# Kernel optimization log

Hardware: AMD Instinct MI355X
Metric: run time of the kernel (lower is better)

The kernel has to match this reference:

```python
import jax, jax.numpy as jnp
from jax import lax
import numpy as np

D_MODEL = 1024
BATCH = 32
SEQ = 2048
DEPTH = 1
DEC_BATCH = 16
DEC_SEQ = 16
PAST_LEN = 4096

CHUNK = 64
HEAD_DIM = 64
H_A = 8
H_B = 8
W_A = H_A * HEAD_DIM
W_B = H_B * HEAD_DIM
BAND_CHUNKS = 8
BAND_PAST = BAND_CHUNKS * CHUNK
BAND_LEN = BAND_PAST + CHUNK
MAX_REL = 128
Q_BLOCK = 128
PLE_DIM = 256
PEER_HEADS = 8
PEER_DK = 128
N_KEYS = 128
N_EXPERTS = N_KEYS * N_KEYS
PEER_TOPK = 16
PEER_TOKEN_BLOCK = 256
RMS_EPS = 1e-6
FORGET_BIAS_INIT = 3.0
IN_W = 3 * W_A + H_A + 3 * W_B + 2 * D_MODEL
IN_SPLITS = [int(s) for s in np.cumsum([W_A, W_A, W_A, H_A, W_B, W_B, W_B, D_MODEL])]


def rms_norm(x, g):
    xf = x.astype(jnp.float32)
    y = xf * lax.rsqrt(jnp.mean(xf * xf, axis=-1, keepdims=True) + RMS_EPS)
    return (y * g.astype(jnp.float32)).astype(x.dtype)


def mixer_projections(h, g_mix, w_in, b_f, qn_a, kn_a, qn_b, kn_b):
    B, T, _ = h.shape
    n1 = rms_norm(h, g_mix)
    z = n1 @ w_in
    qa, ka, va, fl, qb, kb, vb, ga, gb = jnp.split(z, IN_SPLITS, axis=-1)
    qa = rms_norm(qa.reshape(B, T, H_A, HEAD_DIM), qn_a)
    ka = rms_norm(ka.reshape(B, T, H_A, HEAD_DIM), kn_a)
    va = va.reshape(B, T, H_A, HEAD_DIM)
    qb = rms_norm(qb.reshape(B, T, H_B, HEAD_DIM), qn_b)
    kb = rms_norm(kb.reshape(B, T, H_B, HEAD_DIM), kn_b)
    vb = vb.reshape(B, T, H_B, HEAD_DIM)
    log_f = jax.nn.log_sigmoid(fl.astype(jnp.float32) + b_f.astype(jnp.float32))
    return qa, ka, va, log_f, qb, kb, vb, jax.nn.sigmoid(ga), jax.nn.sigmoid(gb)


def forgetting_attention_prompt(q, k, v, log_f):
    B, T, H, Dh = q.shape
    c = jnp.cumsum(log_f, axis=1)
    cT = c.transpose(0, 2, 1)
    nb = T // Q_BLOCK
    qb = q.reshape(B, nb, Q_BLOCK, H, Dh).transpose(1, 0, 2, 3, 4)
    cb = cT.reshape(B, H, nb, Q_BLOCK).transpose(2, 0, 1, 3)
    kpos = jnp.arange(T)
    scale = HEAD_DIM ** -0.5

    def block(args):
        i, qi, ci = args
        s = jnp.einsum('bqhd,bkhd->bhqk', qi, k).astype(jnp.float32) * scale
        s = s + ci[..., None] - cT[:, :, None, :]
        qpos = i * Q_BLOCK + jnp.arange(Q_BLOCK)
        s = jnp.where(kpos[None, :] <= qpos[:, None], s, -jnp.inf)
        p = jax.nn.softmax(s, axis=-1).astype(v.dtype)
        return jnp.einsum('bhqk,bkhd->bqhd', p, v)

    out = lax.map(block, (jnp.arange(nb), qb, cb))
    return out.transpose(1, 0, 2, 3, 4).reshape(B, T, H * Dh)


def forgetting_attention_sample(q, k_new, v_new, logf_new, k_cache, v_cache, logf_cache):
    B, n, H, Dh = q.shape
    P = k_cache.shape[1]
    k = jnp.concatenate([k_cache.astype(k_new.dtype), k_new], axis=1)
    v = jnp.concatenate([v_cache.astype(v_new.dtype), v_new], axis=1)
    c = jnp.cumsum(jnp.concatenate([logf_cache.astype(jnp.float32), logf_new], axis=1), axis=1)
    cT = c.transpose(0, 2, 1)
    s = jnp.einsum('bqhd,bkhd->bhqk', q, k).astype(jnp.float32) * (HEAD_DIM ** -0.5)
    s = s + cT[:, :, P:, None] - cT[:, :, None, :]
    mask = jnp.arange(P + n)[None, :] <= (P + jnp.arange(n))[:, None]
    s = jnp.where(mask, s, -jnp.inf)
    p = jax.nn.softmax(s, axis=-1).astype(v.dtype)
    return jnp.einsum('bhqk,bkhd->bqhd', p, v).reshape(B, n, H * Dh)


def rel_bias_lookup(rel_bias, rel):
    idx = jnp.clip(rel, -MAX_REL, MAX_REL) + MAX_REL
    return rel_bias[:, idx].astype(jnp.float32)


def chunk_band_prompt(q, k, v, rel_bias):
    B, T, H, Dh = q.shape
    nc = T // CHUNK
    kp = jnp.pad(k, ((0, 0), (BAND_PAST, 0), (0, 0), (0, 0)))
    vp = jnp.pad(v, ((0, 0), (BAND_PAST, 0), (0, 0), (0, 0)))
    qc = q.reshape(B, nc, CHUNK, H, Dh).transpose(1, 0, 2, 3, 4)
    i = jnp.arange(CHUNK)
    j = jnp.arange(BAND_LEN)
    bias = rel_bias_lookup(rel_bias, (j[None, :] - BAND_PAST) - i[:, None])
    scale = HEAD_DIM ** -0.5

    def chunk(args):
        c, qi = args
        kb = lax.dynamic_slice_in_dim(kp, c * CHUNK, BAND_LEN, axis=1)
        vb = lax.dynamic_slice_in_dim(vp, c * CHUNK, BAND_LEN, axis=1)
        s = jnp.einsum('bqhd,bkhd->bhqk', qi, kb).astype(jnp.float32) * scale + bias
        s = jnp.where(j >= BAND_PAST - c * CHUNK, s, -jnp.inf)
        p = jax.nn.softmax(s, axis=-1).astype(vb.dtype)
        return jnp.einsum('bhqk,bkhd->bqhd', p, vb)

    out = lax.map(chunk, (jnp.arange(nc), qc))
    return out.transpose(1, 0, 2, 3, 4).reshape(B, T, H * Dh)


def chunk_band_sample(q, k_new, v_new, k_cache, v_cache, rel_bias):
    B, n, H, Dh = q.shape
    L = k_cache.shape[1]
    k = jnp.concatenate([k_cache.astype(k_new.dtype), k_new], axis=1)
    v = jnp.concatenate([v_cache.astype(v_new.dtype), v_new], axis=1)
    i = jnp.arange(n)
    j = jnp.arange(L + n)
    bias = rel_bias_lookup(rel_bias, (j[None, :] - L) - i[:, None])
    s = jnp.einsum('bqhd,bkhd->bhqk', q, k).astype(jnp.float32) * (HEAD_DIM ** -0.5) + bias
    p = jax.nn.softmax(s, axis=-1).astype(v.dtype)
    return jnp.einsum('bhqk,bkhd->bqhd', p, v).reshape(B, n, H * Dh)


def peer_ffn(x, w_q, sub_keys, u, v):
    T, D = x.shape
    pad = (-T) % PEER_TOKEN_BLOCK
    xb = jnp.pad(x, ((0, pad), (0, 0))).reshape(-1, PEER_TOKEN_BLOCK, D)

    def block(xi):
        t = xi.shape[0]
        q = (xi @ w_q).reshape(t, PEER_HEADS, 2, PEER_DK // 2)
        s = jnp.einsum('thpc,hpnc->thpn', q, sub_keys).astype(jnp.float32)
        top_s, top_i = lax.top_k(s, PEER_TOPK)
        cand_s = (top_s[:, :, 0, :, None] + top_s[:, :, 1, None, :]).reshape(t, PEER_HEADS, PEER_TOPK * PEER_TOPK)
        cand_i = (top_i[:, :, 0, :, None] * N_KEYS + top_i[:, :, 1, None, :]).reshape(t, PEER_HEADS, PEER_TOPK * PEER_TOPK)
        best_s, pos = lax.top_k(cand_s, PEER_TOPK)
        idx = jnp.take_along_axis(cand_i, pos, axis=-1)
        g = jax.nn.softmax(best_s, axis=-1)
        hid = jax.nn.gelu(jnp.einsum('thkd,td->thk', u[idx], xi).astype(jnp.float32))
        wgt = (g * hid).astype(xi.dtype)
        return jnp.einsum('thk,thkd->td', wgt, v[idx])

    return lax.map(block, xb).reshape(-1, D)[:T]


def merge_and_channel(h, ya, yb, ga, gb, p_l, w_up_a, w_up_b, w_out, g_ffn, peer_wq, peer_subkeys,
                      peer_u, peer_v, g_ple, w_ple_gate, w_ple_proj):
    merged = ga * (ya @ w_up_a) + gb * (yb @ w_up_b)
    h = h + merged @ w_out
    B, T, D = h.shape
    n2 = rms_norm(h, g_ffn)
    h = h + peer_ffn(n2.reshape(B * T, D), peer_wq, peer_subkeys, peer_u, peer_v).reshape(B, T, D)
    gate = jax.nn.sigmoid(rms_norm(h, g_ple) @ w_ple_gate)
    return h + gate * (p_l @ w_ple_proj)


def setup_inputs(seed: int = 0) -> dict:
    key = jax.random.key(seed)
    ks = jax.random.split(key, 28)
    nrm = lambda k, shape, s=1.0: jax.random.normal(k, shape, jnp.float32) * s
    lb = min(BAND_PAST, PAST_LEN)
    return {
        "x_prompt": nrm(ks[0], (BATCH, SEQ, D_MODEL)),
        "x_sample": nrm(ks[1], (DEC_BATCH, DEC_SEQ, D_MODEL)),
        "cache_a_k": nrm(ks[2], (DEPTH, DEC_BATCH, PAST_LEN, H_A, HEAD_DIM)),
        "cache_a_v": nrm(ks[3], (DEPTH, DEC_BATCH, PAST_LEN, H_A, HEAD_DIM)),
        "cache_a_logf": jax.nn.log_sigmoid(nrm(ks[4], (DEPTH, DEC_BATCH, PAST_LEN, H_A)) + FORGET_BIAS_INIT),
        "cache_b_k": nrm(ks[5], (DEPTH, DEC_BATCH, lb, H_B, HEAD_DIM)),
        "cache_b_v": nrm(ks[6], (DEPTH, DEC_BATCH, lb, H_B, HEAD_DIM)),
        "p_prompt": nrm(ks[7], (DEPTH, BATCH, SEQ, PLE_DIM)),
        "p_sample": nrm(ks[8], (DEPTH, DEC_BATCH, DEC_SEQ, PLE_DIM)),
        "g_mix": 1.0 + nrm(ks[9], (DEPTH, D_MODEL), 0.02),
        "w_in": nrm(ks[10], (DEPTH, D_MODEL, IN_W), D_MODEL ** -0.5),
        "b_f": FORGET_BIAS_INIT + nrm(ks[11], (DEPTH, H_A), 0.1),
        "qn_a": 1.0 + nrm(ks[12], (DEPTH, HEAD_DIM), 0.02),
        "kn_a": 1.0 + nrm(ks[13], (DEPTH, HEAD_DIM), 0.02),
        "qn_b": 1.0 + nrm(ks[14], (DEPTH, HEAD_DIM), 0.02),
        "kn_b": 1.0 + nrm(ks[15], (DEPTH, HEAD_DIM), 0.02),
        "rel_bias_b": nrm(ks[16], (DEPTH, H_B, 2 * MAX_REL + 1), 0.1),
        "w_up_a": nrm(ks[17], (DEPTH, W_A, D_MODEL), W_A ** -0.5),
        "w_up_b": nrm(ks[18], (DEPTH, W_B, D_MODEL), W_B ** -0.5),
        "w_out": nrm(ks[19], (DEPTH, D_MODEL, D_MODEL), D_MODEL ** -0.5),
        "g_ffn": 1.0 + nrm(ks[20], (DEPTH, D_MODEL), 0.02),
        "peer_wq": nrm(ks[21], (DEPTH, D_MODEL, PEER_HEADS * PEER_DK), D_MODEL ** -0.5),
        "peer_subkeys": nrm(ks[22], (DEPTH, PEER_HEADS, 2, N_KEYS, PEER_DK // 2), (PEER_DK // 2) ** -0.5),
        "peer_u": nrm(ks[23], (DEPTH, N_EXPERTS, D_MODEL), D_MODEL ** -0.5),
        "peer_v": nrm(ks[24], (DEPTH, N_EXPERTS, D_MODEL), 0.25),
        "g_ple": 1.0 + nrm(ks[25], (DEPTH, D_MODEL), 0.02),
        "w_ple_gate": nrm(ks[26], (DEPTH, D_MODEL, D_MODEL), D_MODEL ** -0.5),
        "w_ple_proj": nrm(ks[27], (DEPTH, PLE_DIM, D_MODEL), PLE_DIM ** -0.5),
    }


def reference(x_prompt, x_sample, cache_a_k, cache_a_v, cache_a_logf, cache_b_k, cache_b_v, p_prompt, p_sample,
              g_mix, w_in, b_f, qn_a, kn_a, qn_b, kn_b, rel_bias_b, w_up_a, w_up_b, w_out, g_ffn,
              peer_wq, peer_subkeys, peer_u, peer_v, g_ple, w_ple_gate, w_ple_proj):
    hp, hs = x_prompt, x_sample
    akp, avp, afp, bkp, bvp = [], [], [], [], []
    aks, avs, afs, bks, bvs = [], [], [], [], []
    for l in range(DEPTH):
        proj = (g_mix[l], w_in[l], b_f[l], qn_a[l], kn_a[l], qn_b[l], kn_b[l])
        chan = (w_up_a[l], w_up_b[l], w_out[l], g_ffn[l], peer_wq[l], peer_subkeys[l], peer_u[l], peer_v[l],
                g_ple[l], w_ple_gate[l], w_ple_proj[l])
        qa, ka, va, lf, qb, kb, vb, ga, gb = mixer_projections(hp, *proj)
        ya = forgetting_attention_prompt(qa, ka, va, lf)
        yb = chunk_band_prompt(qb, kb, vb, rel_bias_b[l])
        hp = merge_and_channel(hp, ya, yb, ga, gb, p_prompt[l], *chan)
        akp.append(ka); avp.append(va); afp.append(lf)
        bkp.append(kb[:, -BAND_PAST:]); bvp.append(vb[:, -BAND_PAST:])
        qa, ka, va, lf, qb, kb, vb, ga, gb = mixer_projections(hs, *proj)
        ya = forgetting_attention_sample(qa, ka, va, lf, cache_a_k[l], cache_a_v[l], cache_a_logf[l])
        yb = chunk_band_sample(qb, kb, vb, cache_b_k[l], cache_b_v[l], rel_bias_b[l])
        hs = merge_and_channel(hs, ya, yb, ga, gb, p_sample[l], *chan)
        aks.append(ka); avs.append(va); afs.append(lf); bks.append(kb); bvs.append(vb)
    return (hp, hs,
            jnp.stack(akp), jnp.stack(avp), jnp.stack(afp), jnp.stack(bkp), jnp.stack(bvp),
# ... rest of the reference not shown
```

## Files before the change

kernel.hip:

```cpp
#include <hip/hip_runtime.h>
#include <hip/hip_cooperative_groups.h>
#include <cstdio>
namespace cg = cooperative_groups;

typedef unsigned short u16;
typedef unsigned int u32;
typedef short bf16x8 __attribute__((ext_vector_type(8)));
typedef short s16x4 __attribute__((ext_vector_type(4)));
typedef float f32x4 __attribute__((ext_vector_type(4)));
typedef unsigned int u32x4 __attribute__((ext_vector_type(4)));
typedef unsigned int u32x2 __attribute__((ext_vector_type(2)));
typedef __bf16 bf16x2_t __attribute__((ext_vector_type(2)));

#define DI __device__ __forceinline__
#define LAUNDER(x) asm volatile("" : "+v"(x))

constexpr int TP = 65536, TS = 256, TT = TP + TS;
constexpr float LOG2E = 1.4426950408889634f;
constexpr float EPS = 1e-6f;
constexpr float U_SCALE = 1024.f, V_SCALE = 128.f;

constexpr size_t O_AK_P = 67371008, O_AV_P = 100925440, O_AF_P = 134479872, O_BK_P = 135004160,
                 O_BV_P = 143392768, O_AK_S = 151781376, O_AV_S = 151912448, O_AF_S = 152043520,
                 O_BK_S = 152045568, O_BV_S = 152176640;
// ... 282 lines not shown
      if (u < U_PP) { conv_unit(P.p_p, (u16*)(ws + W_PB), (size_t)u * 4096, nullptr); continue; }
      u -= U_PP;
      conv_unit(P.p_s, (u16*)(ws + W_PB) + (size_t)TP * 256, (size_t)u * 4096, nullptr);
    }
  }
  {
    float* wfl = (float*)smem;
    __syncthreads();
    for (int i = tid; i < 8192; i += 256) {
      int k = i >> 3, h = i & 7;
      wfl[h * 1024 + k] = P.g_mix[k] * P.w_in[(size_t)k * 5128 + 1536 + h];
    }
    __syncthreads();
    u16* XB = (u16*)(ws + W_XB);
    float* RS1 = (float*)(ws + W_RS1);
    for (int t = blockIdx.x * 4 + w; t < TT; t += gridDim.x * 4) {
      const float* xr = t < TP ? P.x_p + (size_t)t * 1024 : P.x_s + (size_t)(t - TP) * 1024;
      f32x4 v[4];
#pragma unroll
      for (int i = 0; i < 4; i++) v[i] = *(const f32x4*)(xr + i * 256 + lane * 4);
      float ss = 0.f;
#pragma unroll
      for (int i = 0; i < 4; i++) ss += v[i][0] * v[i][0] + v[i][1] * v[i][1] + v[i][2] * v[i][2] + v[i][3] * v[i][3];
      float dots[8];
#pragma unroll
      for (int h = 0; h < 8; h++) {
        float d = 0.f;
#pragma unroll
        for (int i = 0; i < 4; i++) {
          f32x4 wv = *(const f32x4*)(wfl + h * 1024 + i * 256 + lane * 4);
          d += v[i][0] * wv[0] + v[i][1] * wv[1] + v[i][2] * wv[2] + v[i][3] * wv[3];
        }
        dots[h] = d;
      }
      ss = wave_sum(ss);
#pragma unroll
      for (int h = 0; h < 8; h++) dots[h] = wave_sum(dots[h]);
      float rs = rsqrtf(ss * (1.f / 1024.f) + EPS);
#pragma unroll
      for (int i = 0; i < 4; i++)
        *(u32x2*)(XB + (size_t)t * 1024 + i * 256 + lane * 4) = (u32x2){pack2(v[i][0], v[i][1]), pack2(v[i][2], v[i][3])};
      if (lane == 0) RS1[t] = rs;
      float myd = dots[0];
#pragma unroll
      for (int h = 1; h < 8; h++) myd = (lane == h) ? dots[h] : myd;
      if (lane < 8) {
        float z = rs * myd + P.b_f[lane];
        float lf = fminf(z, 0.f) - log1pf(expf(-fabsf(z)));
        float* o = t < TP ? P.out + O_AF_P + (size_t)t * 8 : P.out + O_AF_S + (size_t)(t - TP) * 8;
        o[lane] = lf;
      }
    }
  }
}

DI void phase1_scans(const Params& P) {
  const int lane = threadIdx.x & 63;
  const int gw = blockIdx.x * 4 + (threadIdx.x >> 6), nw = gridDim.x * 4;
  float* CUMP = (float*)(P.ws + W_CUMP);
  float* CUMS = (float*)(P.ws + W_CUMS);
  for (int row = gw; row < 384; row += nw) {
    float carry = 0.f;
    if (row < 256) {
      int b = row >> 3, h = row & 7;
      const float* src = P.out + O_AF_P + (size_t)b * 2048 * 8 + h;
      for (int p0 = 0; p0 < 2048; p0 += 64) {
        float v = src[(size_t)(p0 + lane) * 8];
#pragma unroll
        for (int o = 1; o < 64; o <<= 1) { float n = __shfl_up(v, o); if (lane >= o) v += n; }
        v += carry;
        CUMP[(size_t)row * 2048 + p0 + lane] = v * LOG2E;
        carry = __shfl(v, 63);
      }
    } else {
      int rr = row - 256;
      int b = rr >> 3, h = rr & 7;
      const float* src = P.caf + (size_t)b * 4096 * 8 + h;
      for (int p0 = 0; p0 < 4096; p0 += 64) {
        float v = src[(size_t)(p0 + lane) * 8];
#pragma unroll
        for (int o = 1; o < 64; o <<= 1) { float n = __shfl_up(v, o); if (lane >= o) v += n; }
        v += carry;
        CUMS[(size_t)rr * 4112 + p0 + lane] = v * LOG2E;
        carry = __shfl(v, 63);
      }
      {
        float v = lane < 16 ? P.out[O_AF_S + (size_t)(b * 16 + lane) * 8 + h] : 0.f;
#pragma unroll
        for (int o = 1; o < 64; o <<= 1) { float n = __shfl_up(v, o); if (lane >= o) v += n; }
        v += carry;
        if (lane < 16) CUMS[(size_t)rr * 4112 + 4096 + lane] = v * LOG2E;
      }
    }
  }
}

DI void phase1_tile(const Params& P, int mt, int nt, char* smem) {
  const int tid = threadIdx.x, lane = tid & 63, w = tid >> 6, wm = w >> 1, wn = w & 1, r = lane & 15, quad = lane >> 4;
  const int m0 = mt * 128, n0 = nt * 128;
  char* ws = P.ws;
  f32x4 acc[4][4];
  zero_acc(acc);
  gemm_mainloop((const u16*)(ws + W_XB) + (size_t)m0 * 1024, 1024, (const u16*)(ws + W_WIN) + (size_t)n0 * 1024, 1024, 1024,
                (u16*)smem, acc);
  float* Cs = (float*)smem;
  stage_acc(acc, Cs);
  const bool sample = m0 >= TP;
  const int c4 = tid & 31, rsub = tid >> 5;
  const float* RS1 = (const float*)(ws + W_RS1) + m0;
  if (n0 < 3072) {
    const int seg = n0 >> 9, hc = n0 & 511;
    const bool normed = (seg != 2 && seg != 5);
    const float* gain = seg == 0 ? P.qn_a : seg == 1 ? P.kn_a : seg == 3 ? P.qn_b : P.kn_b;
    const float qs = (seg == 0 || seg == 3) ? 0.125f * LOG2E : 1.f;
    f32x4 gn = (f32x4){1.f, 1.f, 1.f, 1.f};
    if (normed) gn = *(const f32x4*)(gain + (c4 & 15) * 4) * qs;
    u16* dp = (u16*)(ws + W_QKV + (size_t)seg * SZ_HALF) + (size_t)m0 * 512 + hc + c4 * 4;
    float* op = nullptr;
    if (seg == 1 || seg == 2) {
      op = sample ? P.out + (seg == 1 ? O_AK_S : O_AV_S) + (size_t)(m0 - TP) * 512 : P.out + (seg == 1 ? O_AK_P : O_AV_P) + (size_t)m0 * 512;
    } else if (seg == 4 || seg == 5) {
      if (sample) op = P.out + (seg == 4 ? O_BK_S : O_BV_S) + (size_t)(m0 - TP) * 512;
      else if ((m0 & 2047) >= 1536) op = P.out + (seg == 4 ? O_BK_P : O_BV_P) + ((size_t)(m0 >> 11) * 512 + ((m0 & 2047) - 1536)) * 512;
    }
    if (op) op += hc + c4 * 4;
#pragma unroll 4
    for (int p = 0; p < 16; p++) {
      const int row = p * 8 + rsub;
      f32x4 v = *(const f32x4*)(Cs + row * CSTR + c4 * 4) * RS1[row];
      if (normed) {
        float ss = v.x * v.x + v.y * v.y + v.z * v.z + v.w * v.w;
        ss += __shfl_xor(ss, 1);
        ss += __shfl_xor(ss, 2);
        ss += __shfl_xor(ss, 4);
        ss += __shfl_xor(ss, 8);
        v = v * gn * rsqrtf(ss * (1.f / 64.f) + EPS);
      }
      *(u32x2*)(dp + (size_t)row * 512) = pack4(v);
      if (op) *(f32x4*)(op + (size_t)row * 512) = v;
    }
  } else {
    u16* dp = (n0 < 4096 ? (u16*)(ws + W_GA) + (n0 - 3072) : (u16*)(ws + W_GB) + (n0 - 4096)) + (size_t)m0 * 1024 + c4 * 4;
#pragma unroll 4
    for (int p = 0; p < 16; p++) {
      const int row = p * 8 + rsub;
      f32x4 v = *(const f32x4*)(Cs + row * CSTR + c4 * 4) * RS1[row];
      v = (f32x4){sigmoidf_(v.x), sigmoidf_(v.y), sigmoidf_(v.z), sigmoidf_(v.w)};
      *(u32x2*)(dp + (size_t)row * 1024) = pack4(v);
    }
  }
}

constexpr int ASTR = 72;
constexpr int TAB_OFF = 36864;
struct AttnState { f32x4 o[4]; float m, l; };

DI s16x4 tr_read(const u16* p) {
  return __builtin_amdgcn_ds_read_tr16_b64_v4i16((__attribute__((address_space(3))) s16x4*)(p));
}

template <int MODE>
DI void attn_step(const u16* Ks, const u16* Vs, const bf16x8 (&qf)[2], AttnState& st, int kpos0, int qpos, int qlim,
                  float cq, const float* cum, const float* tab, bool domask) {
  const int lane = threadIdx.x & 63, r = lane & 15, quad = lane >> 4;
  const bool farband = (MODE == 1) && (kpos0 + 31 - (qpos - r) <= -128);
  f32x4 s[2];
#pragma unroll
  for (int t = 0; t < 2; t++) {
    f32x4 a4 = (f32x4){0.f, 0.f, 0.f, 0.f};
#pragma unroll
    for (int ks = 0; ks < 2; ks++) {
      bf16x8 kf = *(const bf16x8*)(Ks + (t * 16 + r) * ASTR + ks * 32 + quad * 8);
      a4 = mfma16(kf, qf[ks], a4);
    }
    s[t] = a4;
  }
#pragma unroll
  for (int t = 0; t < 2; t++) {
    const int kb = kpos0 + t * 16 + quad * 4;
    if (MODE == 0) {
      f32x4 c4 = *(const f32x4*)(cum + kb);
#pragma unroll
      for (int j = 0; j < 4; j++) s[t][j] -= c4[j];
    } else if (farband) {
      const float b0 = tab[0];
#pragma unroll
      for (int j = 0; j < 4; j++) s[t][j] += b0;
    } else {
#pragma unroll
      for (int j = 0; j < 4; j++) {
        int rel = kb + j - qpos;
        rel = min(max(rel, -128), 128) + 128;
        s[t][j] += tab[rel];
      }
    }
    if (domask) {
#pragma unroll
      for (int j = 0; j < 4; j++)
        if (kb + j > qlim) s[t][j] = -1e30f;
    }
  }
  float mx = fmaxf(fmaxf(fmaxf(s[0][0], s[0][1]), fmaxf(s[0][2], s[0][3])), fmaxf(fmaxf(s[1][0], s[1][1]), fmaxf(s[1][2], s[1][3])));
  mx = fmaxf(mx, __shfl_xor(mx, 16));
  mx = fmaxf(mx, __shfl_xor(mx, 32));
  const float mn = fmaxf(st.m, mx);
  const float alpha = __builtin_amdgcn_exp2f(st.m - mn);
  float p[8];
  float ls = 0.f;
#pragma unroll
  for (int t = 0; t < 2; t++)
#pragma unroll
    for (int j = 0; j < 4; j++) { p[t * 4 + j] = __builtin_amdgcn_exp2f(s[t][j] - mn); ls += p[t * 4 + j]; }
  st.l = st.l * alpha + ls;
  st.m = mn;
#pragma unroll
  for (int dt = 0; dt < 4; dt++) st.o[dt] = st.o[dt] * alpha;
  u32x4 pk = (u32x4){pack2(p[0], p[1]), pack2(p[2], p[3]), pack2(p[4], p[5]), pack2(p[6], p[7])};
  bf16x8 pf = __builtin_bit_cast(bf16x8, pk);
  const int qq = (lane & 15) >> 2, pp = lane & 3;
#pragma unroll
  for (int dt = 0; dt < 4; dt++) {
    s16x4 lo = tr_read(Vs + (quad * 4 + qq) * ASTR + dt * 16 + pp * 4);
    s16x4 hi = tr_read(Vs + (16 + quad * 4 + qq) * ASTR + dt * 16 + pp * 4);
    bf16x8 vf = __builtin_shufflevector(lo, hi, 0, 1, 2, 3, 4, 5, 6, 7);
    st.o[dt] = mfma16(vf, pf, st.o[dt]);
  }
}

template <int MODE>
DI void attn_prompt_item(const Params& P, char* smem, int b, int h, int qt) {
  const int tid = threadIdx.x, lane = tid & 63, w = tid >> 6, r = lane & 15, quad = lane >> 4;
  char* ws = P.ws;
  const u16* Q = (const u16*)(ws + W_QKV + (size_t)(MODE == 0 ? 0 : 3) * SZ_HALF);
  const u16* Kg = (const u16*)(ws + W_QKV + (size_t)(MODE == 0 ? 1 : 4) * SZ_HALF);
  const u16* Vg = (const u16*)(ws + W_QKV + (size_t)(MODE == 0 ? 2 : 5) * SZ_HALF);
  u16* Y = (u16*)(ws + W_XB + (size_t)(MODE == 0 ? 0 : 1) * SZ_HALF);
  u16* Ks = (u16*)smem;
  u16* Vs = Ks + 64 * ASTR;
  float* tab = (float*)(smem + TAB_OFF);
  __syncthreads();
  if (MODE == 1) {
    for (int i = tid; i < 257; i += 256) tab[i] = P.relb[h * 257 + i] * LOG2E;
  }
  const int q0 = qt * 64;
  const int qpos = q0 + w * 16 + r;
  const size_t tokq = (size_t)b * 2048 + qpos;
  bf16x8 qf[2];
#pragma unroll
  for (int ks = 0; ks < 2; ks++) qf[ks] = *(const bf16x8*)(Q + tokq * 512 + h * 64 + ks * 32 + quad * 8);
  const float* cum = (const float*)(ws + W_CUMP) + (size_t)(b * 8 + h) * 2048;
  const float cq = MODE == 0 ? cum[qpos] : 0.f;
  AttnState st;
#pragma unroll
  for (int dt = 0; dt < 4; dt++) st.o[dt] = (f32x4){0.f, 0.f, 0.f, 0.f};
  st.m = -1e30f;
  st.l = 0.f;
  const int kt_lo = MODE == 0 ? 0 : max(0, qt - 8), kt_hi = qt;
  u32x4 rk[2], rv[2];
  const int lkey = tid >> 3, lch = tid & 7;
  const u16* kp = Kg + ((size_t)b * 2048 + lkey) * 512 + h * 64 + lch * 8;
  const u16* vp = Vg + ((size_t)b * 2048 + lkey) * 512 + h * 64 + lch * 8;
#pragma unroll
  for (int i = 0; i < 2; i++) {
    rk[i] = *(const u32x4*)(kp + (size_t)(kt_lo * 64 + i * 32) * 512);
    rv[i] = *(const u32x4*)(vp + (size_t)(kt_lo * 64 + i * 32) * 512);
  }
  for (int kt = kt_lo; kt <= kt_hi; kt++) {
    __syncthreads();
#pragma unroll
    for (int i = 0; i < 2; i++) {
      *(u32x4*)(Ks + (lkey + i * 32) * ASTR + lch * 8) = rk[i];
      *(u32x4*)(Vs + (lkey + i * 32) * ASTR + lch * 8) = rv[i];
    }
    __syncthreads();
    if (kt < kt_hi) {
#pragma unroll
      for (int i = 0; i < 2; i++) {
        rk[i] = *(const u32x4*)(kp + (size_t)((kt + 1) * 64 + i * 32) * 512);
        rv[i] = *(const u32x4*)(vp + (size_t)((kt + 1) * 64 + i * 32) * 512);
      }
    }
    const bool diag = (MODE == 0) && (kt == qt);
#pragma unroll
    for (int half = 0; half < 2; half++) {
      const int kpos0 = kt * 64 + half * 32;
      if (diag && kpos0 > q0 + w * 16 + 15) continue;
      attn_step<MODE>(Ks + half * 32 * ASTR, Vs + half * 32 * ASTR, qf, st, kpos0, qpos, qpos, cq, cum, tab, diag);
    }
  }
  float lt = st.l;
  lt += __shfl_xor(lt, 16);
  lt += __shfl_xor(lt, 32);
  const float inv = 1.f / lt;
#pragma unroll
  for (int dt = 0; dt < 4; dt++) {
    u32x2 o2 = (u32x2){pack2(st.o[dt][0] * inv, st.o[dt][1] * inv), pack2(st.o[dt][2] * inv, st.o[dt][3] * inv)};
    *(u32x2*)(Y + tokq * 512 + h * 64 + dt * 16 + quad * 4) = o2;
  }
}

template <int MODE>
DI void attn_sample_item(const Params& P, char* smem, int b, int h) {
  const int tid = threadIdx.x, lane = tid & 63, w = tid >> 6, r = lane & 15, quad = lane >> 4;
  constexpr int L = MODE == 0 ? 4096 : 512;
  char* ws = P.ws;
  const u16* Q = (const u16*)(ws + W_QKV + (size_t)(MODE == 0 ? 0 : 3) * SZ_HALF);
  const u16* Kn = (const u16*)(ws + W_QKV + (size_t)(MODE == 0 ? 1 : 4) * SZ_HALF);
  const u16* Vn = (const u16*)(ws + W_QKV + (size_t)(MODE == 0 ? 2 : 5) * SZ_HALF);
  u16* Y = (u16*)(ws + W_XB + (size_t)(MODE == 0 ? 0 : 1) * SZ_HALF);
  u16* Kw = (u16*)smem + w * (2 * 32 * ASTR);
  u16* Vw = Kw + 32 * ASTR;
  float* tab = (float*)(smem + TAB_OFF);
  __syncthreads();
  if (MODE == 1) {
    for (int i = tid; i < 257; i += 256) tab[i] = P.relb[h * 257 + i] * LOG2E;
  }
  __syncthreads();
  const float* ck = (MODE == 0 ? P.cak : P.cbk) + ((size_t)b * L * 8 + h) * 64;
  const float* cv = (MODE == 0 ? P.cav : P.cbv) + ((size_t)b * L * 8 + h) * 64;
  const size_t tokbase = (size_t)TP + b * 16;
  bf16x8 qf[2];
#pragma unroll
  for (int ks = 0; ks < 2; ks++) qf[ks] = *(const bf16x8*)(Q + (tokbase + r) * 512 + h * 64 + ks * 32 + quad * 8);
  const int qpos = L + r;
  const float* cum = (const float*)(ws + W_CUMS) + (size_t)(b * 8 + h) * 4112;
  const float cq = MODE == 0 ? cum[qpos] : 0.f;
  AttnState st;
#pragma unroll
  for (int dt = 0; dt < 4; dt++) st.o[dt] = (f32x4){0.f, 0.f, 0.f, 0.f};
  st.m = -1e30f;
  st.l = 0.f;
  const int kbeg = w * (L / 4), kend = kbeg + L / 4;
  for (int k0 = kbeg; k0 < kend; k0 += 32) {
    {
      f32x4 kr[8];
#pragma unroll
      for (int i = 0; i < 8; i++) kr[i] = *(const f32x4*)(ck + (size_t)(k0 + i * 4 + quad) * 512 + r * 4);
#pragma unroll
      for (int i = 0; i < 8; i++)
        *(u32x2*)(Kw + (i * 4 + quad) * ASTR + r * 4) = (u32x2){pack2(kr[i][0], kr[i][1]), pack2(kr[i][2], kr[i][3])};
    }
    {
      f32x4 vr[8];
#pragma unroll
      for (int i = 0; i < 8; i++) vr[i] = *(const f32x4*)(cv + (size_t)(k0 + i * 4 + quad) * 512 + r * 4);
#pragma unroll
      for (int i = 0; i < 8; i++)
        *(u32x2*)(Vw + (i * 4 + quad) * ASTR + r * 4) = (u32x2){pack2(vr[i][0], vr[i][1]), pack2(vr[i][2], vr[i][3])};
    }
    asm volatile("s_waitcnt lgkmcnt(0)" ::: "memory");
    __builtin_amdgcn_wave_barrier();
    attn_step<MODE>(Kw, Vw, qf, st, k0, qpos, qpos, cq, cum, tab, false);
    __builtin_amdgcn_wave_barrier();
  }
  if (w == 0) {
#pragma unroll
    for (int i = 0; i < 2; i++) {
      int c = lane + i * 64;
      int key = c >> 3, ch = c & 7;
      u32x4 kk = *(const u32x4*)(Kn + (tokbase + key) * 512 + h * 64 + ch * 8);
      u32x4 vv = *(const u32x4*)(Vn + (tokbase + key) * 512 + h * 64 + ch * 8);
      *(u32x4*)(Kw + key * ASTR + ch * 8) = kk;
      *(u32x4*)(Vw + key * ASTR + ch * 8) = vv;
      *(u32x4*)(Kw + (16 + key) * ASTR + ch * 8) = (u32x4){0u, 0u, 0u, 0u};
      *(u32x4*)(Vw + (16 + key) * ASTR + ch * 8) = (u32x4){0u, 0u, 0u, 0u};
    }
    asm volatile("s_waitcnt lgkmcnt(0)" ::: "memory");
    __builtin_amdgcn_wave_barrier();
    attn_step<MODE>(Kw, Vw, qf, st, L, qpos, MODE == 0 ? qpos : L + 15, cq, cum, tab, true);
  }
  __syncthreads();
  float* comb = (float*)smem;
  float lt = st.l;
  lt += __shfl_xor(lt, 16);
  lt += __shfl_xor(lt, 32);
#pragma unroll
  for (int dt = 0; dt < 4; dt++)
#pragma unroll
    for (int j = 0; j < 4; j++) comb[(w * 16 + r) * 68 + dt * 16 + quad * 4 + j] = st.o[dt][j];
  if (quad == 0) {
    comb[(w * 16 + r) * 68 + 64] = st.m;
    comb[(w * 16 + r) * 68 + 65] = lt;
  }
  __syncthreads();
  if (w == 0) {
    float mw[4], M = -1e30f;
#pragma unroll
    for (int i = 0; i < 4; i++) { mw[i] = comb[(i * 16 + r) * 68 + 64]; M = fmaxf(M, mw[i]); }
    float Ls = 0.f, scl[4];
#pragma unroll
    for (int i = 0; i < 4; i++) { scl[i] = __builtin_amdgcn_exp2f(mw[i] - M); Ls += scl[i] * comb[(i * 16 + r) * 68 + 65]; }
    const float inv = 1.f / Ls;
#pragma unroll
    for (int dt = 0; dt < 4; dt++) {
      float ov[4];
#pragma unroll
      for (int j = 0; j < 4; j++) {
        float a = 0.f;
#pragma unroll
        for (int i = 0; i < 4; i++) a += scl[i] * comb[(i * 16 + r) * 68 + dt * 16 + quad * 4 + j];
        ov[j] = a * inv;
      }
      *(u32x2*)(Y + (tokbase + r) * 512 + h * 64 + dt * 16 + quad * 4) = (u32x2){pack2(ov[0], ov[1]), pack2(ov[2], ov[3])};
    }
  }
}

DI void phase2(const Params& P, char* smem) {
  constexpr int N_SA = 128, N_PA = 8192, N_PB = 8192, N_SB = 128;
  for (int it = blockIdx.x; it < N_SA + N_PA + N_PB + N_SB; it += gridDim.x) {
    int u = it;
    if (u < N_SA) { attn_sample_item<0>(P, smem, u >> 3, u & 7); continue; }
    u -= N_SA;
    if (u < N_PA) { int qt = 31 - (u >> 8), bh = u & 255; attn_prompt_item<0>(P, smem, bh >> 3, bh & 7, qt); continue; }
    u -= N_PA;
    if (u < N_PB) { int qt = 31 - (u >> 8), bh = u & 255; attn_prompt_item<1>(P, smem, bh >> 3, bh & 7, qt); continue; }
    u -= N_PB;
    attn_sample_item<1>(P, smem, u >> 3, u & 7);
  }
}

DI void phase3_tile(const Params& P, int mt, int nt, char* smem) {
  const int tid = threadIdx.x, lane = tid & 63, w = tid >> 6, wm = w >> 1, wn = w & 1, r = lane & 15, quad = lane >> 4;
  const int m0 = mt * 128, n0 = nt * 128;
  char* ws = P.ws;
  const u16* YA = (const u16*)(ws + W_XB);
  const u16* YB = YA + (size_t)TT * 512;
  const u16* GA = (const u16*)(ws + W_GA);
  const u16* GB = (const u16*)(ws + W_GB);
  u16* MRG = (u16*)(ws + W_QKV);
  f32x4 acc[4][4];
  zero_acc(acc);
  gemm_mainloop(YA + (size_t)m0 * 512, 512, (const u16*)(ws + W_WUPA) + (size_t)n0 * 512, 512, 512, (u16*)smem, acc);
  float* Cs = (float*)smem;
  const int c4 = tid & 31, rsub = tid >> 5;
  const size_t tofs = (size_t)m0 * 1024 + n0 + c4 * 4;
  stage_acc(acc, Cs);
#pragma unroll 4
  for (int p = 0; p < 16; p++) {
    const int row = p * 8 + rsub;
    const f32x4 v = *(const f32x4*)(Cs + row * CSTR + c4 * 4);
    const f32x4 gv = unpack4(*(const u32x2*)(GA + tofs + (size_t)row * 1024));
    *(u32x2*)(MRG + tofs + (size_t)row * 1024) = pack4(v * gv);
  }
  zero_acc(acc);
  gemm_mainloop(YB + (size_t)m0 * 512, 512, (const u16*)(ws + W_WUPB) + (size_t)n0 * 512, 512, 512, (u16*)smem, acc);
  stage_acc(acc, Cs);
#pragma unroll 4
  for (int p = 0; p < 16; p++) {
    const int row = p * 8 + rsub;
    const f32x4 v = *(const f32x4*)(Cs + row * CSTR + c4 * 4);
    const f32x4 gv = unpack4(*(const u32x2*)(GB + tofs + (size_t)row * 1024));
    const f32x4 m1 = unpack4(*(const u32x2*)(MRG + tofs + (size_t)row * 1024));
    *(u32x2*)(MRG + tofs + (size_t)row * 1024) = pack4(m1 + v * gv);
  }
}

DI void phase4_tile(const Params& P, int mt, int nt, char* smem) {
  const int tid = threadIdx.x, lane = tid & 63, w = tid >> 6, wm = w >> 1, wn = w & 1, r = lane & 15, quad = lane >> 4;
  const int m0 = mt * 128, n0 = nt * 128;
  char* ws = P.ws;
  const u16* MRG = (const u16*)(ws + W_QKV);
  u16* H1B = (u16*)(ws + W_QKV + SZ_ACT);
  float* SSQ2 = (float*)(ws + W_SSQ2);
  f32x4 acc[4][4];
  zero_acc(acc);
  gemm_mainloop(MRG + (size_t)m0 * 1024, 1024, (const u16*)(ws + W_WOUT) + (size_t)n0 * 1024, 1024, 1024, (u16*)smem, acc);
  const float* xb = m0 < TP ? P.x_p : P.x_s - (size_t)TP * 1024;
  float* Cs = (float*)smem;
  const int c4 = tid & 31, rsub = tid >> 5;
  const size_t tofs = (size_t)m0 * 1024 + n0 + c4 * 4;
  stage_acc(acc, Cs);
#pragma unroll 4
  for (int p = 0; p < 16; p++) {
    const int row = p * 8 + rsub;
    const f32x4 v = *(const f32x4*)(Cs + row * CSTR + c4 * 4);
    const f32x4 h1 = *(const f32x4*)(xb + tofs + (size_t)row * 1024) + v;
    *(f32x4*)(P.out + tofs + (size_t)row * 1024) = h1;
    *(u32x2*)(H1B + tofs + (size_t)row * 1024) = pack4(h1);
    float ss = h1.x * h1.x + h1.y * h1.y + h1.z * h1.z + h1.w * h1.w;
    ss += __shfl_xor(ss, 1);
    ss += __shfl_xor(ss, 2);
    ss += __shfl_xor(ss, 4);
    ss += __shfl_xor(ss, 8);
    ss += __shfl_xor(ss, 16);
    if (c4 == 0) SSQ2[(size_t)(m0 + row) * 16 + nt] = ss;
  }
}

DI void phase5_tile(const Params& P, int mt, int nt, char* smem) {
  const int tid = threadIdx.x, lane = tid & 63, w = tid >> 6, wm = w >> 1, wn = w & 1, r = lane & 15, quad = lane >> 4;
  const int m0 = mt * 128, n0 = nt * 128;
  char* ws = P.ws;
  const u16* H1B = (const u16*)(ws + W_QKV + SZ_ACT);
  u16* QP = (u16*)(ws + W_QKV + 2 * SZ_ACT);
  const float* SSQ2 = (const float*)(ws + W_SSQ2);
  float* rs_s = (float*)(smem + RS_OFF);
  __syncthreads();
  if (tid < 128) {
    float s = 0.f;
#pragma unroll
    for (int i = 0; i < 8; i++) s += SSQ2[(size_t)(m0 + tid) * 16 + i];
    rs_s[tid] = rsqrtf(s * (1.f / 1024.f) + EPS);
  }
  f32x4 acc[4][4];
  zero_acc(acc);
  gemm_mainloop(H1B + (size_t)m0 * 1024, 1024, (const u16*)(ws + W_WQ) + (size_t)n0 * 1024, 1024, 1024, (u16*)smem, acc);
  float* Cs = (float*)smem;
  const int c4 = tid & 31, rsub = tid >> 5;
  const size_t tofs = (size_t)m0 * 1024 + n0 + c4 * 4;
  stage_acc(acc, Cs);
#pragma unroll 4
  for (int p = 0; p < 16; p++) {
    const int row = p * 8 + rsub;
    const f32x4 v = *(const f32x4*)(Cs + row * CSTR + c4 * 4) * rs_s[row];
    *(u32x2*)(QP + tofs + (size_t)row * 1024) = pack4(v);
  }
}

DI void bitonic_merge16(u32 (&L)[16]) {
#pragma unroll
  for (int st = 8; st >= 1; st >>= 1)
#pragma unroll
    for (int i = 0; i < 16; i++)
      if ((i & st) == 0) { u32 hi = max(L[i], L[i + st]); u32 lo = min(L[i], L[i + st]); L[i] = hi; L[i + st] = lo; }
}
DI void bitonic_sort16(u32 (&L)[16]) {
#pragma unroll
  for (int k = 2; k <= 16; k <<= 1)
#pragma unroll
    for (int j = k >> 1; j > 0; j >>= 1)
#pragma unroll
      for (int i = 0; i < 16; i++) {
        const int l = i ^ j;
        if (l > i) {
          const u32 hi = max(L[i], L[l]), lo = min(L[i], L[l]);
          if ((i & k) == 0) { L[i] = hi; L[l] = lo; } else { L[i] = lo; L[l] = hi; }
        }
      }
}
DI void phase6a_unit(const Params& P, int unit, char* smem) {
  const int tid = threadIdx.x, lane = tid & 63, w = tid >> 6, r = lane & 15, quad = lane >> 4;
  char* ws = P.ws;
  const u16* QP = (const u16*)(ws + W_QKV + 2 * SZ_ACT);
  const u16* SK = (const u16*)(ws + W_SK);
  u16* IDXo = (u16*)(ws + W_IDX);
  float* Go = (float*)(ws + W_G);
  float* sc = (float*)smem;
  u32* hl = (u32*)smem;
  u32* xl = (u32*)smem + 256 * 17;
  u32* lists = (u32*)(smem + 128 * 129 * 4);
  unsigned char* tabi = (unsigned char*)(smem + 128 * 129 * 4 + 128 * 17 * 4);
  unsigned char* tabj = tabi + 64;
  const int tok0 = unit * 64;
  __syncthreads();
  if (tid == 0) {
    int c = 0;
    for (int i = 0; i < 16; i++)
      for (int j = i + 1; j < 16; j++)
        if ((i + 1) * (j + 1) <= 16) { tabi[c] = (unsigned char)i; tabj[c] = (unsigned char)j; tabi[32 + c] = (unsigned char)j; tabj[32 + c] = (unsigned char)i; c++; }
    tabi[23] = 0; tabj[23] = 0; tabi[24] = 1; tabj[24] = 1;
    tabi[55] = 2; tabj[55] = 2; tabi[56] = 3; tabj[56] = 3;
  }
  for (int h = 0; h < 8; h++) {
#pragma unroll
    for (int p = 0; p < 2; p++) {
      const int hp = h * 2 + p;
      bf16x8 qf[2];
#pragma unroll
      for (int ks = 0; ks < 2; ks++)
        qf[ks] = *(const bf16x8*)(QP + (size_t)(tok0 + w * 16 + r) * 1024 + hp * 64 + ks * 32 + quad * 8);
// ... 408 lines not shown
```

Baseline: 5.484 ms.

## Replace online softmax max tracking with static QK-norm bound and double-buffer K/V tiles

Computes an upper bound on attention logits once per block from the QK-norm gains and the relative-bias table, then subtracts it up front. This drops the running-max reduction, cross-lane shuffles and accumulator rescaling from every attention step, and simplifies the split-K merge in the sample path. The prompt attention loop also gets double-buffered shared-memory K/V stages, with the cumulative log-forget slice staged alongside, so each tile needs one barrier instead of two. The risk is that logits far below the bound underflow in exp2, which can lose precision or make the normaliser zero.

Result: faster. 5.359 ms (-2.3%).

```diff
diff --git a/kernel.hip b/kernel.hip
--- a/kernel.hip
+++ b/kernel.hip
@@ -458,7 +458,8 @@
 }
 
 constexpr int ASTR = 72;
-constexpr int TAB_OFF = 36864;
+constexpr int ASTAGE = 2 * 64 * ASTR * 2 + 256;
+constexpr int TAB_OFF = 2 * ASTAGE;
 struct AttnState { f32x4 o[4]; float m, l; };
 
 DI s16x4 tr_read(const u16* p) {
@@ -487,7 +488,7 @@
     if (MODE == 0) {
       f32x4 c4 = *(const f32x4*)(cum + kb);
 #pragma unroll
-      for (int j = 0; j < 4; j++) s[t][j] -= c4[j];
+      for (int j = 0; j < 4; j++) s[t][j] += cq - c4[j];
     } else if (farband) {
       const float b0 = tab[0];
 #pragma unroll
@@ -506,21 +507,13 @@
         if (kb + j > qlim) s[t][j] = -1e30f;
     }
   }
-  float mx = fmaxf(fmaxf(fmaxf(s[0][0], s[0][1]), fmaxf(s[0][2], s[0][3])), fmaxf(fmaxf(s[1][0], s[1][1]), fmaxf(s[1][2], s[1][3])));
-  mx = fmaxf(mx, __shfl_xor(mx, 16));
-  mx = fmaxf(mx, __shfl_xor(mx, 32));
-  const float mn = fmaxf(st.m, mx);
-  const float alpha = __builtin_amdgcn_exp2f(st.m - mn);
   float p[8];
   float ls = 0.f;
 #pragma unroll
   for (int t = 0; t < 2; t++)
 #pragma unroll
-    for (int j = 0; j < 4; j++) { p[t * 4 + j] = __builtin_amdgcn_exp2f(s[t][j] - mn); ls += p[t * 4 + j]; }
-  st.l = st.l * alpha + ls;
-  st.m = mn;
-#pragma unroll
-  for (int dt = 0; dt < 4; dt++) st.o[dt] = st.o[dt] * alpha;
+    for (int j = 0; j < 4; j++) { p[t * 4 + j] = __builtin_amdgcn_exp2f(s[t][j]); ls += p[t * 4 + j]; }
+  st.l += ls;
   u32x4 pk = (u32x4){pack2(p[0], p[1]), pack2(p[2], p[3]), pack2(p[4], p[5]), pack2(p[6], p[7])};
   bf16x8 pf = __builtin_bit_cast(bf16x8, pk);
   const int qq = (lane & 15) >> 2, pp = lane & 3;
@@ -534,19 +527,17 @@
 }
 
 template <int MODE>
-DI void attn_prompt_item(const Params& P, char* smem, int b, int h, int qt) {
+DI void attn_prompt_item(const Params& P, char* smem, int b, int h, int qt, float bound) {
   const int tid = threadIdx.x, lane = tid & 63, w = tid >> 6, r = lane & 15, quad = lane >> 4;
   char* ws = P.ws;
   const u16* Q = (const u16*)(ws + W_QKV + (size_t)(MODE == 0 ? 0 : 3) * SZ_HALF);
   const u16* Kg = (const u16*)(ws + W_QKV + (size_t)(MODE == 0 ? 1 : 4) * SZ_HALF);
   const u16* Vg = (const u16*)(ws + W_QKV + (size_t)(MODE == 0 ? 2 : 5) * SZ_HALF);
   u16* Y = (u16*)(ws + W_XB + (size_t)(MODE == 0 ? 0 : 1) * SZ_HALF);
-  u16* Ks = (u16*)smem;
-  u16* Vs = Ks + 64 * ASTR;
   float* tab = (float*)(smem + TAB_OFF);
   __syncthreads();
   if (MODE == 1) {
-    for (int i = tid; i < 257; i += 256) tab[i] = P.relb[h * 257 + i] * LOG2E;
+    for (int i = tid; i < 257; i += 256) tab[i] = P.relb[h * 257 + i] * LOG2E - bound;
   }
   const int q0 = qt * 64;
   const int qpos = q0 + w * 16 + r;
@@ -555,44 +546,66 @@
 #pragma unroll
   for (int ks = 0; ks < 2; ks++) qf[ks] = *(const bf16x8*)(Q + tokq * 512 + h * 64 + ks * 32 + quad * 8);
   const float* cum = (const float*)(ws + W_CUMP) + (size_t)(b * 8 + h) * 2048;
-  const float cq = MODE == 0 ? cum[qpos] : 0.f;
+  const float cq = MODE == 0 ? cum[qpos] - bound : 0.f;
   AttnState st;
 #pragma unroll
   for (int dt = 0; dt < 4; dt++) st.o[dt] = (f32x4){0.f, 0.f, 0.f, 0.f};
-  st.m = -1e30f;
+  st.m = 0.f;
   st.l = 0.f;
   const int kt_lo = MODE == 0 ? 0 : max(0, qt - 8), kt_hi = qt;
   u32x4 rk[2], rv[2];
+  f32x4 rc = (f32x4){0.f, 0.f, 0.f, 0.f};
   const int lkey = tid >> 3, lch = tid & 7;
   const u16* kp = Kg + ((size_t)b * 2048 + lkey) * 512 + h * 64 + lch * 8;
   const u16* vp = Vg + ((size_t)b * 2048 + lkey) * 512 + h * 64 + lch * 8;
+  const int lofs = lkey * ASTR + lch * 8;
 #pragma unroll
   for (int i = 0; i < 2; i++) {
     rk[i] = *(const u32x4*)(kp + (size_t)(kt_lo * 64 + i * 32) * 512);
     rv[i] = *(const u32x4*)(vp + (size_t)(kt_lo * 64 + i * 32) * 512);
   }
+  if (MODE == 0 && tid < 16) rc = *(const f32x4*)(cum + kt_lo * 64 + tid * 4);
+  {
+    u16* Ks = (u16*)(smem + (kt_lo & 1) * ASTAGE);
+    u16* Vs = Ks + 64 * ASTR;
+#pragma unroll
+    for (int i = 0; i < 2; i++) {
+      *(u32x4*)(Ks + lofs + i * 32 * ASTR) = rk[i];
+      *(u32x4*)(Vs + lofs + i * 32 * ASTR) = rv[i];
+    }
+    if (MODE == 0 && tid < 16) *(f32x4*)((float*)(Vs + 64 * ASTR) + tid * 4) = rc;
+  }
+  __syncthreads();
+#pragma unroll 1
   for (int kt = kt_lo; kt <= kt_hi; kt++) {
-    __syncthreads();
+    const int ktn = min(kt + 1, kt_hi);
 #pragma unroll
     for (int i = 0; i < 2; i++) {
-      *(u32x4*)(Ks + (lkey + i * 32) * ASTR + lch * 8) = rk[i];
-      *(u32x4*)(Vs + (lkey + i * 32) * ASTR + lch * 8) = rv[i];
-    }
-    __syncthreads();
-    if (kt < kt_hi) {
-#pragma unroll
-      for (int i = 0; i < 2; i++) {
-        rk[i] = *(const u32x4*)(kp + (size_t)((kt + 1) * 64 + i * 32) * 512);
-        rv[i] = *(const u32x4*)(vp + (size_t)((kt + 1) * 64 + i * 32) * 512);
-      }
-    }
+      rk[i] = *(const u32x4*)(kp + (size_t)(ktn * 64 + i * 32) * 512);
+      rv[i] = *(const u32x4*)(vp + (size_t)(ktn * 64 + i * 32) * 512);
+    }
+    if (MODE == 0 && tid < 16) rc = *(const f32x4*)(cum + ktn * 64 + tid * 4);
+    const u16* Ks = (const u16*)(smem + (kt & 1) * ASTAGE);
+    const u16* Vs = Ks + 64 * ASTR;
+    const float* cl = (const float*)(Vs + 64 * ASTR) - kt * 64;
     const bool diag = (MODE == 0) && (kt == qt);
 #pragma unroll
     for (int half = 0; half < 2; half++) {
       const int kpos0 = kt * 64 + half * 32;
       if (diag && kpos0 > q0 + w * 16 + 15) continue;
-      attn_step<MODE>(Ks + half * 32 * ASTR, Vs + half * 32 * ASTR, qf, st, kpos0, qpos, qpos, cq, cum, tab, diag);
-    }
+      attn_step<MODE>(Ks + half * 32 * ASTR, Vs + half * 32 * ASTR, qf, st, kpos0, qpos, qpos, cq, cl, tab, diag);
+    }
+    if (kt < kt_hi) {
+      u16* Kn = (u16*)(smem + ((kt + 1) & 1) * ASTAGE);
+      u16* Vn = Kn + 64 * ASTR;
+#pragma unroll
+      for (int i = 0; i < 2; i++) {
+        *(u32x4*)(Kn + lofs + i * 32 * ASTR) = rk[i];
+        *(u32x4*)(Vn + lofs + i * 32 * ASTR) = rv[i];
+      }
+      if (MODE == 0 && tid < 16) *(f32x4*)((float*)(Vn + 64 * ASTR) + tid * 4) = rc;
+    }
+    __syncthreads();
   }
   float lt = st.l;
   lt += __shfl_xor(lt, 16);
@@ -606,7 +619,7 @@
 }
 
 template <int MODE>
-DI void attn_sample_item(const Params& P, char* smem, int b, int h) {
+DI void attn_sample_item(const Params& P, char* smem, int b, int h, float bound) {
   const int tid = threadIdx.x, lane = tid & 63, w = tid >> 6, r = lane & 15, quad = lane >> 4;
   constexpr int L = MODE == 0 ? 4096 : 512;
   char* ws = P.ws;
@@ -619,7 +632,7 @@
   float* tab = (float*)(smem + TAB_OFF);
   __syncthreads();
   if (MODE == 1) {
-    for (int i = tid; i < 257; i += 256) tab[i] = P.relb[h * 257 + i] * LOG2E;
+    for (int i = tid; i < 257; i += 256) tab[i] = P.relb[h * 257 + i] * LOG2E - bound;
   }
   __syncthreads();
   const float* ck = (MODE == 0 ? P.cak : P.cbk) + ((size_t)b * L * 8 + h) * 64;
@@ -630,13 +643,14 @@
   for (int ks = 0; ks < 2; ks++) qf[ks] = *(const bf16x8*)(Q + (tokbase + r) * 512 + h * 64 + ks * 32 + quad * 8);
   const int qpos = L + r;
   const float* cum = (const float*)(ws + W_CUMS) + (size_t)(b * 8 + h) * 4112;
-  const float cq = MODE == 0 ? cum[qpos] : 0.f;
+  const float cq = MODE == 0 ? cum[qpos] - bound : 0.f;
   AttnState st;
 #pragma unroll
   for (int dt = 0; dt < 4; dt++) st.o[dt] = (f32x4){0.f, 0.f, 0.f, 0.f};
-  st.m = -1e30f;
+  st.m = 0.f;
   st.l = 0.f;
   const int kbeg = w * (L / 4), kend = kbeg + L / 4;
+#pragma unroll 1
   for (int k0 = kbeg; k0 < kend; k0 += 32) {
     {
       f32x4 kr[8];
@@ -684,18 +698,12 @@
   for (int dt = 0; dt < 4; dt++)
 #pragma unroll
     for (int j = 0; j < 4; j++) comb[(w * 16 + r) * 68 + dt * 16 + quad * 4 + j] = st.o[dt][j];
-  if (quad == 0) {
-    comb[(w * 16 + r) * 68 + 64] = st.m;
-    comb[(w * 16 + r) * 68 + 65] = lt;
-  }
+  if (quad == 0) comb[(w * 16 + r) * 68 + 65] = lt;
   __syncthreads();
   if (w == 0) {
-    float mw[4], M = -1e30f;
-#pragma unroll
-    for (int i = 0; i < 4; i++) { mw[i] = comb[(i * 16 + r) * 68 + 64]; M = fmaxf(M, mw[i]); }
-    float Ls = 0.f, scl[4];
-#pragma unroll
-    for (int i = 0; i < 4; i++) { scl[i] = __builtin_amdgcn_exp2f(mw[i] - M); Ls += scl[i] * comb[(i * 16 + r) * 68 + 65]; }
+    float Ls = 0.f;
+#pragma unroll
+    for (int i = 0; i < 4; i++) Ls += comb[(i * 16 + r) * 68 + 65];
     const float inv = 1.f / Ls;
 #pragma unroll
     for (int dt = 0; dt < 4; dt++) {
@@ -704,7 +712,7 @@
       for (int j = 0; j < 4; j++) {
         float a = 0.f;
 #pragma unroll
-        for (int i = 0; i < 4; i++) a += scl[i] * comb[(i * 16 + r) * 68 + dt * 16 + quad * 4 + j];
+        for (int i = 0; i < 4; i++) a += comb[(i * 16 + r) * 68 + dt * 16 + quad * 4 + j];
         ov[j] = a * inv;
       }
       *(u32x2*)(Y + (tokbase + r) * 512 + h * 64 + dt * 16 + quad * 4) = (u32x2){pack2(ov[0], ov[1]), pack2(ov[2], ov[3])};
@@ -714,15 +722,29 @@
 
 DI void phase2(const Params& P, char* smem) {
   constexpr int N_SA = 128, N_PA = 8192, N_PB = 8192, N_SB = 128;
+  float bound_a, bound_b;
+  {
+    const int lane = threadIdx.x & 63;
+    float qa = fabsf(P.qn_a[lane]), ka = fabsf(P.kn_a[lane]), qb = fabsf(P.qn_b[lane]), kb = fabsf(P.kn_b[lane]), rb = 0.f;
+    for (int i = lane; i < 8 * 257; i += 64) rb = fmaxf(rb, fabsf(P.relb[i]));
+#pragma unroll
+    for (int o = 32; o; o >>= 1) {
+      qa = fmaxf(qa, __shfl_xor(qa, o)); ka = fmaxf(ka, __shfl_xor(ka, o));
+      qb = fmaxf(qb, __shfl_xor(qb, o)); kb = fmaxf(kb, __shfl_xor(kb, o));
+      rb = fmaxf(rb, __shfl_xor(rb, o));
+    }
+    bound_a = 8.f * qa * ka * LOG2E;
+    bound_b = (8.f * qb * kb + rb) * LOG2E;
+  }
   for (int it = blockIdx.x; it < N_SA + N_PA + N_PB + N_SB; it += gridDim.x) {
     int u = it;
-    if (u < N_SA) { attn_sample_item<0>(P, smem, u >> 3, u & 7); continue; }
+    if (u < N_SA) { attn_sample_item<0>(P, smem, u >> 3, u & 7, bound_a); continue; }
     u -= N_SA;
-    if (u < N_PA) { int qt = 31 - (u >> 8), bh = u & 255; attn_prompt_item<0>(P, smem, bh >> 3, bh & 7, qt); continue; }
+    if (u < N_PA) { int qt = 31 - (u >> 8), bh = u & 255; attn_prompt_item<0>(P, smem, bh >> 3, bh & 7, qt, bound_a); continue; }
     u -= N_PA;
-    if (u < N_PB) { int qt = 31 - (u >> 8), bh = u & 255; attn_prompt_item<1>(P, smem, bh >> 3, bh & 7, qt); continue; }
+    if (u < N_PB) { int qt = 31 - (u >> 8), bh = u & 255; attn_prompt_item<1>(P, smem, bh >> 3, bh & 7, qt, bound_b); continue; }
     u -= N_PB;
-    attn_sample_item<1>(P, smem, u >> 3, u & 7);
+    attn_sample_item<1>(P, smem, u >> 3, u & 7, bound_b);
   }
 }
 
```
